# Kernel tuning notes

Hardware: AMD Instinct MI355X
Metric: run time of the kernel (lower is better)

## Reference

```python
"""Hybrid bidirectional encoder layer (Hymba-style parallel head groups), run on two request batches with shared weights.

Each layer (sandwich RMSNorm around both sub-layers):
  h   = RMSNorm_pre(x)
  p   = h @ W_in  -> [q | k | v | gmlp_u | gmlp_v]   (one combined input projection)
  A   = windowed GQA (+-128 tokens, learned per-head sink logit, partial rotary theta=5e5)
  G   = chunked gMLP spatial gating: u * (W_s LN(v) + b_s), 128x128 W_s per channel group
  m   = concat(RMSNorm(A), RMSNorm(G)) @ W_o          (one output projection)
  x   = x + RMSNorm_post(m)
  f   = SiLU(dw3(gate)) * dw3(up) @ W_down, dw3 = centred depthwise conv width 3
  x   = x + RMSNorm_post2(f)

Inputs:  x_prompt (BATCH, SEQ, D_MODEL), x_sample (DEC_BATCH, DEC_SEQ, D_MODEL), weights stacked over DEPTH.
Outputs: (y_prompt (BATCH, SEQ, D_MODEL), y_sample (DEC_BATCH, DEC_SEQ, D_MODEL)).
"""
import jax, jax.numpy as jnp
from jax import lax

D_MODEL = 1024
BATCH = 4
SEQ = 8192
DEPTH = 1
DEC_BATCH = 16
DEC_SEQ = 4096

D_MIX = D_MODEL
D_ATTN = D_MIX // 2
D_GMLP = D_MIX - D_ATTN
HEAD_DIM = 64
N_Q_HEADS = D_ATTN // HEAD_DIM
N_KV_HEADS = 2
Q_PER_KV = N_Q_HEADS // N_KV_HEADS
ROT_DIM = HEAD_DIM // 4
ROPE_THETA = 500000.0
WINDOW = 128
BLOCK = 128
N_GMLP_GROUPS = 8
GMLP_GROUP_DIM = D_GMLP // N_GMLP_GROUPS
CHUNK = 128
D_FF = 2816
CONV_W = 3
EPS = 1e-6
D_Q = N_Q_HEADS * HEAD_DIM
D_KV = N_KV_HEADS * HEAD_DIM
D_IN_PROJ = D_Q + 2 * D_KV + 2 * D_GMLP


def _rmsnorm(x, g):
    xf = x.astype(jnp.float32)
    y = xf * lax.rsqrt(jnp.mean(xf * xf, axis=-1, keepdims=True) + EPS)
    return (y * g.astype(jnp.float32)).astype(x.dtype)


def _layernorm(x, g, b):
    xf = x.astype(jnp.float32)
    mu = jnp.mean(xf, axis=-1, keepdims=True)
    var = jnp.mean(jnp.square(xf - mu), axis=-1, keepdims=True)
    y = (xf - mu) * lax.rsqrt(var + EPS)
    return (y * g.astype(jnp.float32) + b.astype(jnp.float32)).astype(x.dtype)


def _partial_rope(x):
    L = x.shape[1]
    half = ROT_DIM // 2
    inv_freq = ROPE_THETA ** (-jnp.arange(0, ROT_DIM, 2, dtype=jnp.float32) / ROT_DIM)
    ang = jnp.arange(L, dtype=jnp.float32)[:, None] * inv_freq[None, :]
    cos = jnp.cos(ang)[None, :, None, :]
    sin = jnp.sin(ang)[None, :, None, :]
    xr = x[..., :ROT_DIM].astype(jnp.float32)
    x1, x2 = xr[..., :half], xr[..., half:]
    rot = jnp.concatenate([x1 * cos - x2 * sin, x2 * cos + x1 * sin], axis=-1)
    return jnp.concatenate([rot.astype(x.dtype), x[..., ROT_DIM:]], axis=-1)


def _windowed_gqa(q, k, v, sink):
    B, L = q.shape[0], q.shape[1]
    nb = L // BLOCK
    qb = q.reshape(B, nb, BLOCK, N_KV_HEADS, Q_PER_KV, HEAD_DIM)
    pad = ((0, 0), (1, 1), (0, 0), (0, 0), (0, 0))
    kp = jnp.pad(k.reshape(B, nb, BLOCK, N_KV_HEADS, HEAD_DIM), pad)
    vp = jnp.pad(v.reshape(B, nb, BLOCK, N_KV_HEADS, HEAD_DIM), pad)
    kb = jnp.concatenate([kp[:, :-2], kp[:, 1:-1], kp[:, 2:]], axis=2)
    vb = jnp.concatenate([vp[:, :-2], vp[:, 1:-1], vp[:, 2:]], axis=2)
    scale = HEAD_DIM ** -0.5
    scores = jnp.einsum('bnqkgd,bnskd->bnkgqs', qb, kb,
                        preferred_element_type=jnp.float32) * scale
    a = jnp.arange(BLOCK)[:, None]
    s = jnp.arange(3 * BLOCK)[None, :]
    band = jnp.abs(s - BLOCK - a) <= WINDOW
    kpos = jnp.arange(nb)[:, None] * BLOCK - BLOCK + jnp.arange(3 * BLOCK)[None, :]
    inside = (kpos >= 0) & (kpos < L)
    mask = band[None, :, :] & inside[:, None, :]
    scores = jnp.where(mask[None, :, None, None, :, :], scores, jnp.finfo(jnp.float32).min)
    sink_b = jnp.broadcast_to(sink.astype(jnp.float32).reshape(1, 1, N_KV_HEADS, Q_PER_KV, 1, 1),
                              scores.shape[:-1] + (1,))
    p = jax.nn.softmax(jnp.concatenate([scores, sink_b], axis=-1), axis=-1)[..., :-1]
    out = jnp.einsum('bnkgqs,bnskd->bnqkgd', p.astype(v.dtype), vb)
    return out.reshape(B, L, D_ATTN)


def _chunked_gmlp(u, v, ln_g, ln_b, w_s, b_s):
    B, L = u.shape[0], u.shape[1]
    nc = L // CHUNK
    u = jax.nn.gelu(u, approximate=False)
    v = _layernorm(jax.nn.gelu(v, approximate=False), ln_g, ln_b)
    vc = v.reshape(B, nc, CHUNK, N_GMLP_GROUPS, GMLP_GROUP_DIM)
    sg = jnp.einsum('gij,bcjgd->bcigd', w_s, vc) + b_s.T[None, None, :, :, None]
    out = u.reshape(B, nc, CHUNK, N_GMLP_GROUPS, GMLP_GROUP_DIM) * sg
    return out.reshape(B, L, D_GMLP)


def _dwconv3(h, w, b):
    hp = jnp.pad(h, ((0, 0), (1, 1), (0, 0)))
    return hp[:, :-2] * w[0] + hp[:, 1:-1] * w[1] + hp[:, 2:] * w[2] + b


def _layer(x, norm_mix_pre, w_in, attn_sink, gmlp_ln_g, gmlp_ln_b, gmlp_w_s, gmlp_b_s,
           out_norm_attn, out_norm_gmlp, w_o, norm_mix_post, norm_ffn_pre, w_ffn_in,
           conv_w, conv_b, w_ffn_out, norm_ffn_post):
    B, L, _ = x.shape
    h = _rmsnorm(x, norm_mix_pre)
    p = h @ w_in
    o1 = D_Q
    o2 = o1 + D_KV
    o3 = o2 + D_KV
    o4 = o3 + D_GMLP
    q = _partial_rope(p[..., :o1].reshape(B, L, N_Q_HEADS, HEAD_DIM))
    k = _partial_rope(p[..., o1:o2].reshape(B, L, N_KV_HEADS, HEAD_DIM))
    v = p[..., o2:o3].reshape(B, L, N_KV_HEADS, HEAD_DIM)
    attn = _windowed_gqa(q, k, v, attn_sink)
    gm = _chunked_gmlp(p[..., o3:o4], p[..., o4:], gmlp_ln_g, gmlp_ln_b, gmlp_w_s, gmlp_b_s)
    mixed = jnp.concatenate([_rmsnorm(attn, out_norm_attn), _rmsnorm(gm, out_norm_gmlp)], axis=-1)
    x = x + _rmsnorm(mixed @ w_o, norm_mix_post)
    h = _rmsnorm(x, norm_ffn_pre)
    up = _dwconv3(h @ w_ffn_in, conv_w, conv_b)
    f = jax.nn.silu(up[..., :D_FF]) * up[..., D_FF:]
    x = x + _rmsnorm(f @ w_ffn_out, norm_ffn_post)
    return x


def _trunk(x, norm_mix_pre, w_in, attn_sink, gmlp_ln_g, gmlp_ln_b, gmlp_w_s, gmlp_b_s,
           out_norm_attn, out_norm_gmlp, w_o, norm_mix_post, norm_ffn_pre, w_ffn_in,
           conv_w, conv_b, w_ffn_out, norm_ffn_post):
    for l in range(DEPTH):
        x = _layer(x, norm_mix_pre[l], w_in[l], attn_sink[l], gmlp_ln_g[l], gmlp_ln_b[l],
                   gmlp_w_s[l], gmlp_b_s[l], out_norm_attn[l], out_norm_gmlp[l], w_o[l],
                   norm_mix_post[l], norm_ffn_pre[l], w_ffn_in[l], conv_w[l], conv_b[l],
                   w_ffn_out[l], norm_ffn_post[l])
    return x


def setup_inputs(seed: int = 0) -> dict:
    key = jax.random.key(seed)
    ks = jax.random.split(key, 20)
    f32 = jnp.float32

    def nrm(k, shape, scale):
        return jax.random.normal(k, shape, f32) * scale

    def gain(k, shape):
        return 1.0 + 0.05 * jax.random.normal(k, shape, f32)

    return {
        "x_prompt": nrm(ks[0], (BATCH, SEQ, D_MODEL), 1.0),
        "x_sample": nrm(ks[1], (DEC_BATCH, DEC_SEQ, D_MODEL), 1.0),
        "norm_mix_pre": gain(ks[2], (DEPTH, D_MODEL)),
        "w_in": nrm(ks[3], (DEPTH, D_MODEL, D_IN_PROJ), D_MODEL ** -0.5),
        "attn_sink": nrm(ks[4], (DEPTH, N_Q_HEADS), 0.5),
        "gmlp_ln_g": gain(ks[5], (DEPTH, D_GMLP)),
        "gmlp_ln_b": nrm(ks[6], (DEPTH, D_GMLP), 0.02),
        "gmlp_w_s": nrm(ks[7], (DEPTH, N_GMLP_GROUPS, CHUNK, CHUNK), CHUNK ** -0.5),
        "gmlp_b_s": 1.0 + nrm(ks[8], (DEPTH, N_GMLP_GROUPS, CHUNK), 0.02),
        "out_norm_attn": gain(ks[9], (DEPTH, D_ATTN)),
        "out_norm_gmlp": gain(ks[10], (DEPTH, D_GMLP)),
        "w_o": nrm(ks[11], (DEPTH, D_MIX, D_MODEL), D_MIX ** -0.5),
        "norm_mix_post": gain(ks[12], (DEPTH, D_MODEL)),
        "norm_ffn_pre": gain(ks[13], (DEPTH, D_MODEL)),
        "w_ffn_in": nrm(ks[14], (DEPTH, D_MODEL, 2 * D_FF), D_MODEL ** -0.5),
        "conv_w": nrm(ks[15], (DEPTH, CONV_W, 2 * D_FF), CONV_W ** -0.5),
        "conv_b": nrm(ks[16], (DEPTH, 2 * D_FF), 0.02),
        "w_ffn_out": nrm(ks[17], (DEPTH, D_FF, D_MODEL), D_FF ** -0.5),
        "norm_ffn_post": gain(ks[18], (DEPTH, D_MODEL)),
    }


def reference(x_prompt, x_sample, norm_mix_pre, w_in, attn_sink, gmlp_ln_g, gmlp_ln_b,
              gmlp_w_s, gmlp_b_s, out_norm_attn, out_norm_gmlp, w_o, norm_mix_post,
              norm_ffn_pre, w_ffn_in, conv_w, conv_b, w_ffn_out, norm_ffn_post):
    y_prompt = _trunk(x_prompt, norm_mix_pre, w_in, attn_sink, gmlp_ln_g, gmlp_ln_b,
                      gmlp_w_s, gmlp_b_s, out_norm_attn, out_norm_gmlp, w_o, norm_mix_post,
                      norm_ffn_pre, w_ffn_in, conv_w, conv_b, w_ffn_out, norm_ffn_post)
    y_sample = _trunk(x_sample, norm_mix_pre, w_in, attn_sink, gmlp_ln_g, gmlp_ln_b,
                      gmlp_w_s, gmlp_b_s, out_norm_attn, out_norm_gmlp, w_o, norm_mix_post,
                      norm_ffn_pre, w_ffn_in, conv_w, conv_b, w_ffn_out, norm_ffn_post)
    return (y_prompt, y_sample)
```

## Files before the change

### kernel.hip

```cpp
#include <hip/hip_runtime.h>
#include <hip/hip_cooperative_groups.h>
#include <cstdio>
#include <cstdint>
namespace cg = cooperative_groups;
namespace pg8 {
#define PG8_LAS __attribute__((address_space(3)))
typedef unsigned short bf16_t;
typedef short bf16x8 __attribute__((ext_vector_type(8)));
typedef float f32x4 __attribute__((ext_vector_type(4)));
typedef unsigned u32x4 __attribute__((ext_vector_type(4)));
constexpr int BM = 256, BK = 64, HALF = 128, HTB = HALF * BK * 2  , STAGE_BYTES = 8 * HTB, NXCD = 8, WGM = 8;

__host__ __device__ __forceinline__ int lds_byte(int r, int c) { const int st = (r >> 4) * 2 + (c >> 5), rr = r & 15, cc = c & 31, ob = rr * 64 + cc * 2; return st * 1024 + (ob ^ (((ob >> 9) & 1) << 5)); }
__host__ __device__ __forceinline__ void stage_rc(int b, int& R, int& C) { const int st = b / 1024, sb = b % 1024, swz = sb ^ (((sb >> 9) & 1) << 5); R = (st >> 1) * 16 + swz / 64; C = (st & 1) * 32 + (swz % 64) / 2; }
__host__ __device__ __forceinline__ int perm32(int rho) { const int n = rho >> 4, i = rho & 15; return 8 * (i >> 2) + 4 * n + (i & 3); }

struct Unit { int pm, pn; };
struct Gemm { const bf16_t* A; const bf16_t* Bt; int M, N, K; int a_wrs = 64, a_hrows = 128, a_trows = 256; };

struct StaticOrder {
    int nM, nN, nwg, G, c;
    __host__ __device__ void init(int M, int N, int G_, int c_) { nM = M / BM; nN = N / BM; nwg = nM * nN; G = G_; c = c_; }
    __host__ __device__ bool next(int i, Unit& u) const {
        const long L = (long)i * G + c; if (L >= nwg) return false;
        int wgid = (int)L; { const int q = nwg / NXCD, r = nwg % NXCD, xcd = wgid % NXCD, off = wgid / NXCD; wgid = (xcd < r ? xcd * (q + 1) : r * (q + 1) + (xcd - r) * q) + off; }
        const int nig = WGM * nN, gid = wgid / nig, fm = gid * WGM, gsz = (nM - fm) < WGM ? (nM - fm) : WGM;
        u.pm = fm + ((wgid % nig) % gsz); u.pn = (wgid % nig) / gsz; return true;
    }
    __device__ __forceinline__ void a_ready(const Unit&) const {}
    __device__ __forceinline__ void done(const Unit&) const {}
};

__device__ __forceinline__ unsigned cvt_pk_bf16(float lo, float hi) { unsigned r; asm volatile("v_cvt_pk_bf16_f32 %0, %1, %2" : "=v"(r) : "v"(lo), "v"(hi)); return r; }
typedef float f32x2 __attribute__((ext_vector_type(2)));
__device__ __forceinline__ f32x2 gelu_pk(f32x2 v) {
    const f32x2 av = __builtin_elementwise_abs(v), d = av * 0.2316418882f + 1.0f;
    f32x2 t; t.x = __builtin_amdgcn_rcpf(d.x); t.y = __builtin_amdgcn_rcpf(d.y);
    f32x2 q = t * 0.5307027145f + (-0.7265760135f); q = q * t + 0.7107068705f; q = q * t + (-0.142248368f); q = q * t + 0.127414796f; q = q * t;
    const f32x2 s = (v * v) * (-0.72134752044f);
    f32x2 e; e.x = __builtin_amdgcn_exp2f(s.x); e.y = __builtin_amdgcn_exp2f(s.y);
    const f32x2 m = v * (q * e), r = v - m;
// ... 11 lines not shown
#pragma unroll
        for (int bj = 0; bj < 2; ++bj)
#pragma unroll
            for (int n = 0; n < 2; ++n) bv[bj][n] = bias ? *(const f32x4*)(bias + bcol0 + bj * HALF + 4 * n) : (f32x4){0.f, 0.f, 0.f, 0.f};
#pragma unroll
        for (int ai = 0; ai < 2; ++ai)
#pragma unroll
            for (int m = 0; m < 4; ++m) { bf16_t* rowp = base + (size_t)(row0 + ai * HALF + m * 16) * ldc + col0;
#pragma unroll
                for (int bj = 0; bj < 2; ++bj) { f32x4 v0 = acc[ai][bj][m][0] + bv[bj][0], v1 = acc[ai][bj][m][1] + bv[bj][1];
                    if (ACT == 1) { f32x2 a = gelu_pk((f32x2){v0[0], v0[1]}), b = gelu_pk((f32x2){v0[2], v0[3]}), c = gelu_pk((f32x2){v1[0], v1[1]}), d = gelu_pk((f32x2){v1[2], v1[3]});
                        v0 = (f32x4){a.x, a.y, b.x, b.y}; v1 = (f32x4){c.x, c.y, d.x, d.y}; }
                    v0 = v0 * sc; v1 = v1 * sc; u32x4 w; w.x = cvt_pk_bf16(v0[0], v0[1]); w.y = cvt_pk_bf16(v0[2], v0[3]); w.z = cvt_pk_bf16(v1[0], v1[1]); w.w = cvt_pk_bf16(v1[2], v1[3]);
                    *(u32x4*)(rowp + bj * HALF) = w; } }
    }
};
template <class Epi, class Sched, bool ALIGN_EPI = false, bool SP2 = false>
__device__ __forceinline__ void gemm_phase(PG8_LAS unsigned char* lds, const Gemm g, const Sched& S, const Epi& E) {
    const int tid = threadIdx.x, wid = __builtin_amdgcn_readfirstlane(tid >> 6), lane = tid & 63, wr = wid >> 2, wc = wid & 3, fr = lane & 15, fq = lane >> 4;
    const int K = g.K, nt = K / BK;
    unsigned voffA[2], voffB[2];
#pragma unroll
    for (int i = 0; i < 2; ++i) { int R, C; stage_rc(tid * 16 + i * 8192, R, C); const int Rb = Epi::PERM ? ((R & ~31) + perm32(R & 31)) : R;
        voffA[i] = (unsigned)(((R >> 6) * g.a_wrs + (R & 63)) * K + C) * 2u; voffB[i] = (unsigned)(Rb * K + C) * 2u; }
    const size_t kstep = (size_t)(BK * 2);
    const size_t hstep = (size_t)HALF * K * 2;
    const size_t tstep = 2 * hstep;
    const size_t hstepA = (size_t)g.a_hrows * K * 2, tstepA = (size_t)g.a_trows * K * 2;
    const unsigned ldsw = (unsigned)wid * 1024u;
    const int aoff = lds_byte(wr * 64 + fr, fq * 8), boff = lds_byte(wc * 32 + fr, fq * 8);
#define PG8_SA(b, h) (((b) * 2 + (h)) * HTB)
#define PG8_SB(b, h) ((4 + (b) * 2 + (h)) * HTB)
#define PG8_STAGE(bufoff, gbase, voff) do { _Pragma("unroll") for (int _i = 0; _i < 2; ++_i) \
        __builtin_amdgcn_global_load_lds((const unsigned*)((const char*)(gbase) + (voff)[_i]), (PG8_LAS unsigned*)(lds + (bufoff) + ldsw + _i * 8192), 16, 0, 0); } while (0)
#define PG8_LDA(dst, b, h) do { _Pragma("unroll") for (int m = 0; m < 4; ++m) _Pragma("unroll") for (int k = 0; k < 2; ++k) dst[m][k] = *(const PG8_LAS bf16x8*)(lds + PG8_SA(b, h) + aoff + m * 2048 + k * 1024); } while (0)
#define PG8_LDB(dst, b, h) do { _Pragma("unroll") for (int n = 0; n < 2; ++n) _Pragma("unroll") for (int k = 0; k < 2; ++k) dst[n][k] = *(const PG8_LAS bf16x8*)(lds + PG8_SB(b, h) + boff + n * 2048 + k * 1024); } while (0)
#define PG8_MMA(ai, bj, At, Bt) do { __builtin_amdgcn_s_setprio(1); _Pragma("unroll") for (int m = 0; m < 4; ++m) _Pragma("unroll") for (int n = 0; n < 2; ++n) _Pragma("unroll") for (int k = 0; k < 2; ++k) \
        acc[ai][bj][m][n] = __builtin_amdgcn_mfma_f32_16x16x32_bf16(Bt[n][k], At[m][k], acc[ai][bj][m][n], 0, 0, 0); __builtin_amdgcn_s_setprio(0); } while (0)
#define PG8_WAIT_V(n) asm volatile("s_waitcnt vmcnt(" #n ")" ::: "memory")
#define PG8_WAIT_L(n) asm volatile("s_waitcnt lgkmcnt(" #n ")" ::: "memory")
#define PG8_BAR __builtin_amdgcn_s_barrier()
#define PG8_SCHED __builtin_amdgcn_sched_barrier(0)
    Unit cur, nxt; int ui = 0;
    if (!S.next(0, cur)) return;
    f32x4 acc[2][2][4][2];
#pragma unroll
    for (int a = 0; a < 2; ++a)
// ... 68 lines not shown
#pragma unroll
                    for (int n = 0; n < 2; ++n) acc[a][b][m][n] = (f32x4){0.f, 0.f, 0.f, 0.f};
        cur = nxt; cA = nA; cB = nB; ++ui;
        if constexpr (ALIGN_EPI) { if (wr == 1) PG8_BAR; }
    }
    PG8_WAIT_V(0);
    if constexpr (!ALIGN_EPI) { if (wr == 0) PG8_BAR; }
    PG8_BAR;
    if constexpr (Epi::AFTER_DRAIN) { E.fused(acc, cur, wr, wc, fr, fq, lds, wid, lane); S.done(cur); }
#undef PG8_SA
#undef PG8_SB
#undef PG8_STAGE
#undef PG8_LDA
#undef PG8_LDB
#undef PG8_MMA
#undef PG8_WAIT_V
#undef PG8_WAIT_L
#undef PG8_BAR
#undef PG8_SCHED
}
}

namespace pg8 {
template <int CTRL> __device__ __forceinline__ float dpp0(float v) { return __int_as_float(__builtin_amdgcn_update_dpp(0, __float_as_int(v), CTRL, 0xf, 0xf, true)); }
struct EpiConvSilu {
    static constexpr bool PERM = true, AFTER_DRAIN = false;
    bf16_t* F; const float* cw; const float* cb; int dff, nrows, t1;
    template <bool MASKED>
    __device__ __forceinline__ void core(const f32x4 (&acc)[2][2][4][2], int t0, int i0, int ch0, int fr) const {
        f32x4 w0[2][2], w1[2][2], w2[2][2], bb[2][2];
#pragma unroll
        for (int bj = 0; bj < 2; ++bj)
#pragma unroll
            for (int n = 0; n < 2; ++n) { const int c = bj * dff + ch0 + 4 * n;
                w0[bj][n] = *(const f32x4*)(cw + c); w1[bj][n] = *(const f32x4*)(cw + 2 * dff + c); w2[bj][n] = *(const f32x4*)(cw + 4 * dff + c); bb[bj][n] = *(const f32x4*)(cb + c); }
#pragma unroll
        for (int ai = 0; ai < 2; ++ai)
#pragma unroll
            for (int m = 0; m < 4; ++m) {
                const int i = 64 * ai + 16 * m + fr, t = t0 + i;
                float ml = 1.f, mr = 1.f;
                if (MASKED) { ml = (i == i0) ? 0.f : 1.f; mr = (i == i0 - 1) ? 0.f : 1.f; }
                float cv[2][2][4];
#pragma unroll
                for (int bj = 0; bj < 2; ++bj)
#pragma unroll
                    for (int n = 0; n < 2; ++n)
#pragma unroll
                        for (int e = 0; e < 4; ++e) {
                            const float v = acc[ai][bj][m][n][e];
                            float wl = w0[bj][n][e], wr_ = w2[bj][n][e];
                            if (MASKED) { wl *= ml; wr_ *= mr; }
                            float c = __builtin_fmaf(w1[bj][n][e], v, bb[bj][n][e]);
                            c = __builtin_fmaf(wl, dpp0<0x111>(v), c);
                            c = __builtin_fmaf(wr_, dpp0<0x101>(v), c);
                            if (m > 0) c = __builtin_fmaf(wl, dpp0<0x10F>(acc[ai][bj][m - 1][n][e]), c);
                            else if (ai == 1) c = __builtin_fmaf(wl, dpp0<0x10F>(acc[0][bj][3][n][e]), c);
                            if (m < 3) c = __builtin_fmaf(wr_, dpp0<0x11F>(acc[ai][bj][m + 1][n][e]), c);
                            else if (ai == 0) c = __builtin_fmaf(wr_, dpp0<0x11F>(acc[1][bj][0][n][e]), c);
                            cv[bj][n][e] = c;
                        }
                float f[2][4];
#pragma unroll
                for (int n = 0; n < 2; ++n)
#pragma unroll
                    for (int e = 0; e < 4; ++e) { const float gte = cv[0][n][e]; const float sg = gte * __builtin_amdgcn_rcpf(1.0f + __builtin_amdgcn_exp2f(-1.4426950408889634f * gte)); f[n][e] = sg * cv[1][n][e]; }
                u32x4 o; o.x = cvt_pk_bf16(f[0][0], f[0][1]); o.y = cvt_pk_bf16(f[0][2], f[0][3]); o.z = cvt_pk_bf16(f[1][0], f[1][1]); o.w = cvt_pk_bf16(f[1][2], f[1][3]);
                const bool ok = (i >= 1) && (i <= 126) && (t < nrows);
                if (ok) *(u32x4*)(F + (size_t)t * dff + ch0) = o;
            }
    }
    __device__ __forceinline__ void operator()(const f32x4 (&acc)[2][2][4][2], const Unit& u, int wr, int wc, int fr, int fq) const {
        const int ch0 = u.pn * 128 + wc * 32 + 8 * fq, t0 = u.pm * 252 - 1 + wr * 126;
        const int s = (t0 + 4096) & ~4095, i0 = s - t0;
        const bool has = (i0 <= 127) && (s <= nrows) && (s >= t1 || (s & 8191) == 0);
        if (has) core<true>(acc, t0, i0, ch0, fr); else core<false>(acc, t0, i0, ch0, fr);
    }
};
}

constexpr int DM = 1024, T1 = 4 * 8192, T2 = 16 * 4096, TT = T1 + T2;
constexpr int L1 = 8192, L2 = 4096;
constexpr int NIN = 1792, DFF = 2816, NF1 = 2 * DFF;
constexpr int OQ = 0, OK_ = 512, OV = 640, OU = 768, OVG = 1280;
constexpr float EPS = 1e-6f;
constexpr int NTHR = 512;
typedef unsigned short bf16;
typedef short bf16x8 __attribute__((ext_vector_type(8)));
typedef float f32x4 __attribute__((ext_vector_type(4)));
typedef unsigned u32x4 __attribute__((ext_vector_type(4)));
typedef unsigned u32x2 __attribute__((ext_vector_type(2)));
#define LAS __attribute__((address_space(3)))

// ... 58 lines not shown
#pragma unroll
    for (int j = 0; j < 4; ++j) { const f32x4 gg = gr[64 * j]; u32x2 w; w.x = pk2(v[j].x * rstd * gg.x, v[j].y * rstd * gg.y); w.y = pk2(v[j].z * rstd * gg.z, v[j].w * rstd * gg.w); o8[64 * j] = w; }
}
__device__ __forceinline__ void phase_prologue(const Params& p, LAS unsigned char* lds) {
    const int tid = threadIdx.x, lane = tid & 63, wave = tid >> 6;
    LAS float* scr = (LAS float*)(lds + wave * 16384);
    const int gw = blockIdx.x * 8 + wave, NGW = gridDim.x * 8;
    bf16* WtIn = (bf16*)(p.ws + WS_WIN); bf16* WtO = (bf16*)(p.ws + WS_WO); bf16* WtF1 = (bf16*)(p.ws + WS_WF1); bf16* WtF2 = (bf16*)(p.ws + WS_WF2);
    constexpr int I_IN = (DM / 64) * (NIN / 32), I_O = (DM / 64) * (DM / 32), I_F1 = (DM / 64) * (NF1 / 32), I_F2 = (DFF / 64) * (DM / 32);
    constexpr int NITEMS = I_IN + I_O + I_F1 + I_F2;
    for (int it = gw; it < NITEMS; it += NGW) {
        int r = it;
        if (r < I_IN) { transpose_item<false>(p.w_in, DM, NIN, WtIn, scr, r, lane); continue; } r -= I_IN;
        if (r < I_O) { transpose_item<false>(p.w_o, DM, DM, WtO, scr, r, lane); continue; } r -= I_O;
        if (r < I_F1) { transpose_item<true>(p.w_f1, DM, NF1, WtF1, scr, r, lane); continue; } r -= I_F1;
        transpose_item<false>(p.w_f2, DFF, DM, WtF2, scr, r, lane);
    }
    const int gt = blockIdx.x * NTHR + tid, NGT = gridDim.x * NTHR;
    bf16* WsB = (bf16*)(p.ws + WS_WS);
    for (int i = gt; i < 8 * 128 * 128; i += NGT) WsB[i] = (bf16)f2bf(p.w_s[i]);
    float* rope = (float*)(p.ws + WS_ROPE);
    for (int i = gt; i < 8192 * 8; i += NGT) { const int pos = i >> 3, j = i & 7; const float inv = powf(500000.0f, -(float)(2 * j) / 16.0f); const float ang = (float)pos * inv; float sn, cs; sincosf(ang, &sn, &cs); rope[2 * i] = cs; rope[2 * i + 1] = sn; }
    bf16* XN = (bf16*)(p.ws + WS_R0);
    for (int m = gw; m < TT; m += NGW) rms_row_to_bf16(xrow(p, m), p.g_mix_pre, XN + (size_t)m * DM, lane);
}

__device__ __forceinline__ void phase_e1(const Params& p) {
    bf16* P = (bf16*)(p.ws + WS_R1); const float* rope = (const float*)(p.ws + WS_ROPE);
    const size_t gt = (size_t)blockIdx.x * NTHR + threadIdx.x, NGT = (size_t)gridDim.x * NTHR;
    for (size_t i = gt; i < (size_t)TT * 80; i += NGT) {
        const int r = (int)(i / 80), e = (int)(i % 80), hh = e >> 3, j = e & 7; const int pos = r & (seqlen(r) - 1);
        bf16* q = P + (size_t)r * NIN + hh * 64 + j; const float x1 = bf2f(q[0]), x2 = bf2f(q[8]);
        const float cs = rope[(pos * 8 + j) * 2], sn = rope[(pos * 8 + j) * 2 + 1];
        q[0] = (bf16)f2bf(x1 * cs - x2 * sn); q[8] = (bf16)f2bf(x2 * cs + x1 * sn);
    }
    for (size_t i = gt; i < (size_t)TT * 1024; i += NGT) {
        const int r = (int)(i >> 10), c = (int)(i & 1023); bf16* q = P + (size_t)r * NIN + OU + c; q[0] = (bf16)f2bf(gelu_exact(bf2f(q[0])));
    }
}
__device__ __forceinline__ void phase_attn_naive(const Params& p) {
    const bf16* P = (const bf16*)(p.ws + WS_R1); float* AT = (float*)(p.ws + WS_R2);
    const size_t gt = (size_t)blockIdx.x * NTHR + threadIdx.x, NGT = (size_t)gridDim.x * NTHR;
    for (size_t i = gt; i < (size_t)TT * 8; i += NGT) {
        const int h = (int)(i % 8); const int r = (int)(i / 8); const int L = seqlen(r), pos = r & (L - 1), kvh = h >> 2;
        float q[64], o[64];
        const bf16* qp = P + (size_t)r * NIN + h * 64;
#pragma unroll
// ... 203 lines not shown
#pragma unroll
            for (int r = 0; r < 16; ++r) acc[r] = 0.f;
#pragma unroll
            for (int ks = 0; ks < 8; ++ks) { const LAS unsigned* ap = (const LAS unsigned*)(lds + (64 * g + 32 * db + r32) * VNPITCH + (16 * ks + 8 * h) * 2);
                const u32x4 av = (u32x4){ap[0], ap[1], ap[2], ap[3]}; acc = __builtin_amdgcn_mfma_f32_32x32x16_bf16(__builtin_bit_cast(bf16x8, av), bfr[ks], acc, 0, 0, 0); }
            const bf16* up = P + (size_t)row * NIN + OU + 64 * g + 32 * db + 4 * h; bf16* op = MIX + (size_t)row * DM + 512 + 64 * g + 32 * db + 4 * h;
#pragma unroll
            for (int gq = 0; gq < 4; ++gq) { const u32x2 uu = *(const u32x2*)(up + 8 * gq);
                const float o0 = __uint_as_float(uu.x << 16) * (acc[4 * gq] + bsv), o1 = __uint_as_float(uu.x & 0xffff0000u) * (acc[4 * gq + 1] + bsv);
                const float o2 = __uint_as_float(uu.y << 16) * (acc[4 * gq + 2] + bsv), o3 = __uint_as_float(uu.y & 0xffff0000u) * (acc[4 * gq + 3] + bsv);
                ss += (o0 * o0 + o1 * o1) + (o2 * o2 + o3 * o3);
                u32x2 wv; wv.x = pk2(o0, o1); wv.y = pk2(o2, o3); *(u32x2*)(op + 8 * gq) = wv; }
        }
        ss += __shfl_xor(ss, 32);
        if (h == 0) ssq[g * 128 + 32 * ib + r32] = ss;
    }
    mix_normalize(MIX + (size_t)rb * DM + 512, p.g_gmlp, lds, tid);
}
__device__ __forceinline__ void phase_mixer(const Params& p, LAS unsigned char* lds) {
    for (int u = blockIdx.x; u < TT / 128; u += gridDim.x) attn_unit(p, lds, u);
    for (int u = blockIdx.x; u < TT / 128; u += gridDim.x) gmlp_unit(p, lds, u);
    __syncthreads();
}
__device__ __forceinline__ void phase_r3(const Params& p) {
    const bf16* M = (const bf16*)(p.ws + WS_R1); bf16* H2 = (bf16*)(p.ws + WS_R0);
    const int lane = threadIdx.x & 63, gw = blockIdx.x * 8 + (threadIdx.x >> 6), NGW = gridDim.x * 8;
    for (int r = gw; r < TT; r += NGW) {
        const f32x4* xr = (const f32x4*)xrow(p, r) + lane; const u32x2* mr = (const u32x2*)(M + (size_t)r * DM) + lane;
        f32x4 mv[4], xv[4]; float s = 0.f;
#pragma unroll
        for (int j = 0; j < 4; ++j) { const u32x2 w = mr[64 * j]; mv[j] = (f32x4){__uint_as_float(w.x << 16), __uint_as_float(w.x & 0xffff0000u), __uint_as_float(w.y << 16), __uint_as_float(w.y & 0xffff0000u)};
            xv[j] = xr[64 * j]; s += (mv[j].x * mv[j].x + mv[j].y * mv[j].y) + (mv[j].z * mv[j].z + mv[j].w * mv[j].w); }
        const float rstd = 1.f / sqrtf(wave_sum(s) * (1.f / DM) + EPS); float s2 = 0.f;
        f32x4* orow = (f32x4*)(p.out + (size_t)r * DM) + lane;
#pragma unroll
        for (int j = 0; j < 4; ++j) { const f32x4 g = ((const f32x4*)p.g_mix_post)[lane + 64 * j]; xv[j] = xv[j] + mv[j] * rstd * g; orow[64 * j] = xv[j];
            s2 += (xv[j].x * xv[j].x + xv[j].y * xv[j].y) + (xv[j].z * xv[j].z + xv[j].w * xv[j].w); }
        const float rstd2 = 1.f / sqrtf(wave_sum(s2) * (1.f / DM) + EPS);
        u32x2* o8 = (u32x2*)(H2 + (size_t)r * DM) + lane;
#pragma unroll
        for (int j = 0; j < 4; ++j) { const f32x4 g = ((const f32x4*)p.g_ffn_pre)[lane + 64 * j]; u32x2 w; w.x = pk2(xv[j].x * rstd2 * g.x, xv[j].y * rstd2 * g.y); w.y = pk2(xv[j].z * rstd2 * g.z, xv[j].w * rstd2 * g.w); o8[64 * j] = w; }
    }
}
constexpr int ZCH = 16384;
__device__ __forceinline__ void phase_conv_naive(const Params& p, int chunk) {
    const bf16* Z = (const bf16*)(p.ws + WS_R1); bf16* F = (bf16*)(p.ws + WS_F);
    const size_t gt = (size_t)blockIdx.x * NTHR + threadIdx.x, NGT = (size_t)gridDim.x * NTHR;
    for (size_t idx = gt; idx < (size_t)ZCH * DFF; idx += NGT) {
        const int c = (int)(idx % DFF), lr = (int)(idx / DFF), r = chunk * ZCH + lr; const int L = seqlen(r), pos = r & (L - 1);
        const int cg_ = (c >> 7) * 256 + (c & 127), cu = cg_ + 128;
        const bf16* z = Z + (size_t)lr * NF1;
        const bool hl = pos > 0, hr = pos < L - 1;
        const float g0 = hl ? bf2f(z[cg_ - NF1]) : 0.f, g1 = bf2f(z[cg_]), g2 = hr ? bf2f(z[cg_ + NF1]) : 0.f;
        const float u0 = hl ? bf2f(z[cu - NF1]) : 0.f, u1 = bf2f(z[cu]), u2 = hr ? bf2f(z[cu + NF1]) : 0.f;
        const float* cw = p.conv_w;
        const float gg = g0 * cw[c] + g1 * cw[NF1 + c] + g2 * cw[2 * NF1 + c] + p.conv_b[c];
        const float uu = u0 * cw[DFF + c] + u1 * cw[NF1 + DFF + c] + u2 * cw[2 * NF1 + DFF + c] + p.conv_b[DFF + c];
        const float sl = gg / (1.0f + __expf(-gg));
        F[(size_t)r * DFF + c] = (bf16)f2bf(sl * uu);
    }
}
__device__ __forceinline__ void phase_r6(const Params& p) {
    const bf16* Y = (const bf16*)(p.ws + WS_R0);
    const int lane = threadIdx.x & 63, gw = blockIdx.x * 8 + (threadIdx.x >> 6), NGW = gridDim.x * 8;
    for (int r = gw; r < TT; r += NGW) {
        const u32x2* mr = (const u32x2*)(Y + (size_t)r * DM) + lane; f32x4* orow = (f32x4*)(p.out + (size_t)r * DM) + lane;
        f32x4 mv[4], xv[4]; float s = 0.f;
#pragma unroll
        for (int j = 0; j < 4; ++j) { const u32x2 w = mr[64 * j]; mv[j] = (f32x4){__uint_as_float(w.x << 16), __uint_as_float(w.x & 0xffff0000u), __uint_as_float(w.y << 16), __uint_as_float(w.y & 0xffff0000u)};
            xv[j] = orow[64 * j]; s += (mv[j].x * mv[j].x + mv[j].y * mv[j].y) + (mv[j].z * mv[j].z + mv[j].w * mv[j].w); }
        const float rstd = 1.f / sqrtf(wave_sum(s) * (1.f / DM) + EPS);
#pragma unroll
        for (int j = 0; j < 4; ++j) { const f32x4 g = ((const f32x4*)p.g_ffn_post)[lane + 64 * j]; orow[64 * j] = xv[j] + mv[j] * rstd * g; }
    }
}

constexpr int LDS_BYTES = 147456;
template <class Epi>
__device__ __forceinline__ void run_gemm(LAS unsigned char* lds, const bf16* A, const bf16* Bt, int M, int N, int K, const Epi& E) {
    pg8::Gemm g{A, Bt, M, N, K}; pg8::StaticOrder S; S.init(M, N, (int)gridDim.x, (int)blockIdx.x);
    pg8::gemm_phase<Epi, pg8::StaticOrder, true, true>(lds, g, S, E);
}
constexpr int NPHASE = 22;
__global__ void __launch_bounds__(NTHR, 2) mega_fwd(Params p) {
    extern __shared__ __attribute__((aligned(16))) unsigned char lds_raw[];
    LAS unsigned char* lds = (LAS unsigned char*)lds_raw;
    cg::grid_group grid = cg::this_grid();
    unsigned char* ws = p.ws;
    const int lo = p.ph_lo, hi = p.ph_hi;
#define IN(k) (lo <= (k) && (k) < hi)
#define SEAM(k) do { if (IN(k) && IN((k) + 1)) grid.sync(); } while (0)
    if (IN(0)) phase_prologue(p, lds);
    SEAM(0);
    if (IN(1)) { pg8::EpiBf16<0> E{(bf16*)(ws + WS_R1), NIN, nullptr, 0, 0, 1.f}; run_gemm(lds, (const bf16*)(ws + WS_R0), (const bf16*)(ws + WS_WIN), TT, NIN, DM, E); }
    SEAM(1);
    if (IN(2)) phase_e1(p);
    SEAM(2);
#if defined(MIXER_NAIVE)
    if (IN(3)) { phase_attn_naive(p); phase_gmlp_stats(p); }
    SEAM(3);
    if (IN(4)) phase_gmlp_naive(p);
    SEAM(4);
    if (IN(5)) phase_mixnorm(p);
    SEAM(5);
#else
    if (IN(3)) phase_mixer(p, lds);
    if (IN(3) && IN(6)) grid.sync();
#endif
    if (IN(6)) { pg8::EpiBf16<0> E{(bf16*)(ws + WS_R1), DM, nullptr, 0, 0, 1.f}; run_gemm(lds, (const bf16*)(ws + WS_R0), (const bf16*)(ws + WS_WO), TT, DM, DM, E); }
    SEAM(6);
    if (IN(7)) phase_r3(p);
    SEAM(7);
#if defined(CONV_NAIVE)
    for (int c = 0; c < 6; ++c) {
        if (IN(8 + 2 * c)) { pg8::EpiBf16<0> E{(bf16*)(ws + WS_R1), NF1, nullptr, 0, 0, 1.f}; run_gemm(lds, (const bf16*)(ws + WS_R0) + (size_t)c * ZCH * DM, (const bf16*)(ws + WS_WF1), ZCH, NF1, DM, E); }
        SEAM(8 + 2 * c);
        if (IN(9 + 2 * c)) phase_conv_naive(p, c);
        SEAM(9 + 2 * c);
    }
#else
    if (IN(8)) { pg8::EpiConvSilu E{(bf16*)(ws + WS_F), p.conv_w, p.conv_b, DFF, TT, T1};
        pg8::Gemm g{(const bf16*)(ws + WS_R0) - DM, (const bf16*)(ws + WS_WF1), 391 * 256, NF1, DM, 126, 64, 252};
        pg8::StaticOrder S; S.init(391 * 256, NF1, (int)gridDim.x, (int)blockIdx.x);
        pg8::gemm_phase<pg8::EpiConvSilu, pg8::StaticOrder, true, true>(lds, g, S, E); }
    if (IN(8) && IN(20)) grid.sync();
#endif
    if (IN(20)) { pg8::EpiBf16<0> E{(bf16*)(ws + WS_R0), DM, nullptr, 0, 0, 1.f}; run_gemm(lds, (const bf16*)(ws + WS_F), (const bf16*)(ws + WS_WF2), TT, DM, DFF, E); }
    SEAM(20);
    if (IN(21)) phase_r6(p);
}

extern "C" void kernel_launch(void* const* d_in, const int* in_sizes, int n_in, void* d_out, int out_size, void* d_ws, size_t ws_size, hipStream_t stream) {
    static int grid = 0;
    if (grid == 0) {
        if (n_in != 19 || out_size != TT * DM || ws_size < WS_END) { fprintf(stderr, "kernel_launch: unexpected shapes n_in %d out %d ws %zu\n", n_in, out_size, ws_size); grid = -1; return; }
        int dev = 0, cus = 0, per_cu = 0;
        (void)hipGetDevice(&dev); (void)hipDeviceGetAttribute(&cus, hipDeviceAttributeMultiprocessorCount, dev);
        if (hipFuncSetAttribute((const void*)mega_fwd, hipFuncAttributeMaxDynamicSharedMemorySize, LDS_BYTES) != hipSuccess) { fprintf(stderr, "hipFuncSetAttribute failed\n"); grid = -1; return; }
        if (hipOccupancyMaxActiveBlocksPerMultiprocessor(&per_cu, (const void*)mega_fwd, NTHR, LDS_BYTES) != hipSuccess || per_cu < 1) { fprintf(stderr, "occupancy query: %d\n", per_cu); per_cu = 1; }
        (void)hipGetLastError();
        grid = cus * 1;
    }
    if (grid < 0) return;
    Params p{};
    p.xp = (const float*)d_in[0]; p.xs = (const float*)d_in[1]; p.g_mix_pre = (const float*)d_in[2]; p.w_in = (const float*)d_in[3]; p.sink = (const float*)d_in[4];
    p.ln_g = (const float*)d_in[5]; p.ln_b = (const float*)d_in[6]; p.w_s = (const float*)d_in[7]; p.b_s = (const float*)d_in[8]; p.g_attn = (const float*)d_in[9];
    p.g_gmlp = (const float*)d_in[10]; p.w_o = (const float*)d_in[11]; p.g_mix_post = (const float*)d_in[12]; p.g_ffn_pre = (const float*)d_in[13]; p.w_f1 = (const float*)d_in[14];
    p.conv_w = (const float*)d_in[15]; p.conv_b = (const float*)d_in[16]; p.w_f2 = (const float*)d_in[17]; p.g_ffn_post = (const float*)d_in[18];
    p.out = (float*)d_out; p.ws = (unsigned char*)d_ws;
#if defined(MULTI_LAUNCH)
// ... 9 lines not shown
```

Measured before the change: 3.646 ms.

## Fuse rope/GELU into in-proj epilogue, retile conv epilogue, batch row norms

Adds an in-projection GEMM epilogue that applies partial rotary embedding to q/k columns and GELU to gMLP columns. This removes the separate phase_e1 pass and one grid sync. The conv+SiLU epilogue gets a new A-row mapping (a_mode 1) so each lane handles 8 consecutive tokens, with DPP shifts only at the edges. The prologue RMSNorm, r3 and r6 now process 2-4 rows per wave to interleave the reductions, and PROBE_MASK timing hooks are added (off by default). The risk is correctness of the new row permutation and of the rope lane pairing.

```diff
diff --git a/kernel.hip b/kernel.hip
--- a/kernel.hip
+++ b/kernel.hip
@@ -3,6 +3,9 @@
 #include <cstdio>
 #include <cstdint>
 namespace cg = cooperative_groups;
+#ifndef PROBE_MASK
+#define PROBE_MASK 0
+#endif
 namespace pg8 {
 #define PG8_LAS __attribute__((address_space(3)))
 typedef unsigned short bf16_t;
@@ -16,7 +19,8 @@
 __host__ __device__ __forceinline__ int perm32(int rho) { const int n = rho >> 4, i = rho & 15; return 8 * (i >> 2) + 4 * n + (i & 3); }
 
 struct Unit { int pm, pn; };
-struct Gemm { const bf16_t* A; const bf16_t* Bt; int M, N, K; int a_wrs = 64, a_hrows = 128, a_trows = 256; };
+struct Gemm { const bf16_t* A; const bf16_t* Bt; int M, N, K; int a_wrs = 64, a_hrows = 128, a_trows = 256, a_mode = 0;
+    __device__ __forceinline__ int arow(int R) const { return a_mode == 0 ? (R >> 6) * a_wrs + (R & 63) : (R >> 6) * a_wrs + (R & 15) * 8 + ((R >> 4) & 3); } };
 
 struct StaticOrder {
     int nM, nN, nwg, G, c;
@@ -74,7 +78,7 @@
     unsigned voffA[2], voffB[2];
 #pragma unroll
     for (int i = 0; i < 2; ++i) { int R, C; stage_rc(tid * 16 + i * 8192, R, C); const int Rb = Epi::PERM ? ((R & ~31) + perm32(R & 31)) : R;
-        voffA[i] = (unsigned)(((R >> 6) * g.a_wrs + (R & 63)) * K + C) * 2u; voffB[i] = (unsigned)(Rb * K + C) * 2u; }
+        voffA[i] = (unsigned)(g.arow(R) * K + C) * 2u; voffB[i] = (unsigned)(Rb * K + C) * 2u; }
     const size_t kstep = (size_t)(BK * 2);
     const size_t hstep = (size_t)HALF * K * 2;
     const size_t tstep = 2 * hstep;
@@ -189,53 +193,83 @@
 }
 
 namespace pg8 {
+struct EpiInProj {
+    static constexpr bool PERM = true, AFTER_DRAIN = false;
+    bf16_t* O; int ldc; const float* rope; int t1;
+    __device__ __forceinline__ void operator()(const f32x4 (&acc)[2][2][4][2], const Unit& u, int wr, int wc, int fr, int fq) const {
+        const int row0 = u.pm * BM + wr * 64 + fr, col0 = u.pn * BM + wc * 32 + 8 * fq;
+        const bool gel = u.pn >= 3, ropew = (u.pn < 3) && ((wc & 1) == 0);
+#pragma unroll
+        for (int ai = 0; ai < 2; ++ai)
+#pragma unroll
+            for (int m = 0; m < 4; ++m) { const int row = row0 + ai * HALF + m * 16; bf16_t* rowp = O + (size_t)row * ldc + col0;
+#pragma unroll
+                for (int bj = 0; bj < 2; ++bj) { f32x4 v0 = acc[ai][bj][m][0], v1 = acc[ai][bj][m][1];
+                    if (gel) { f32x2 a = gelu_pk((f32x2){v0[0], v0[1]}), b = gelu_pk((f32x2){v0[2], v0[3]}), c = gelu_pk((f32x2){v1[0], v1[1]}), d = gelu_pk((f32x2){v1[2], v1[3]});
+                        v0 = (f32x4){a.x, a.y, b.x, b.y}; v1 = (f32x4){c.x, c.y, d.x, d.y}; }
+                    else if (ropew && !(u.pn == 2 && bj == 1)) {
+                        const int pos = row & ((row < t1 ? 8192 : 4096) - 1); const f32x4* rp = (const f32x4*)(rope + (size_t)pos * 16);
+                        const f32x4 r0 = rp[0], r1 = rp[1], r2 = rp[2], r3 = rp[3];
+                        f32x4 p0, p1;
+#pragma unroll
+                        for (int e = 0; e < 4; ++e) { p0[e] = __shfl_xor(v0[e], 16); p1[e] = __shfl_xor(v1[e], 16); }
+                        if (fq < 2) { const float sg = fq == 0 ? -1.f : 1.f;
+                            v0 = (f32x4){v0[0] * r0[0] + sg * p0[0] * r0[1], v0[1] * r0[2] + sg * p0[1] * r0[3], v0[2] * r1[0] + sg * p0[2] * r1[1], v0[3] * r1[2] + sg * p0[3] * r1[3]};
+                            v1 = (f32x4){v1[0] * r2[0] + sg * p1[0] * r2[1], v1[1] * r2[2] + sg * p1[1] * r2[3], v1[2] * r3[0] + sg * p1[2] * r3[1], v1[3] * r3[2] + sg * p1[3] * r3[3]}; }
+                    }
+                    u32x4 w; w.x = cvt_pk_bf16(v0[0], v0[1]); w.y = cvt_pk_bf16(v0[2], v0[3]); w.z = cvt_pk_bf16(v1[0], v1[1]); w.w = cvt_pk_bf16(v1[2], v1[3]);
+                    *(u32x4*)(rowp + bj * HALF) = w; } }
+    }
+};
+}
+
+namespace pg8 {
+typedef unsigned u32x2 __attribute__((ext_vector_type(2)));
 template <int CTRL> __device__ __forceinline__ float dpp0(float v) { return __int_as_float(__builtin_amdgcn_update_dpp(0, __float_as_int(v), CTRL, 0xf, 0xf, true)); }
+template <int CTRL> __device__ __forceinline__ f32x4 dpp0v(f32x4 v) { return (f32x4){dpp0<CTRL>(v[0]), dpp0<CTRL>(v[1]), dpp0<CTRL>(v[2]), dpp0<CTRL>(v[3])}; }
 struct EpiConvSilu {
     static constexpr bool PERM = true, AFTER_DRAIN = false;
     bf16_t* F; const float* cw; const float* cb; int dff, nrows, t1;
     template <bool MASKED>
     __device__ __forceinline__ void core(const f32x4 (&acc)[2][2][4][2], int t0, int i0, int ch0, int fr) const {
-        f32x4 w0[2][2], w1[2][2], w2[2][2], bb[2][2];
-#pragma unroll
-        for (int bj = 0; bj < 2; ++bj)
-#pragma unroll
-            for (int n = 0; n < 2; ++n) { const int c = bj * dff + ch0 + 4 * n;
-                w0[bj][n] = *(const f32x4*)(cw + c); w1[bj][n] = *(const f32x4*)(cw + 2 * dff + c); w2[bj][n] = *(const f32x4*)(cw + 4 * dff + c); bb[bj][n] = *(const f32x4*)(cb + c); }
-#pragma unroll
-        for (int ai = 0; ai < 2; ++ai)
-#pragma unroll
-            for (int m = 0; m < 4; ++m) {
-                const int i = 64 * ai + 16 * m + fr, t = t0 + i;
-                float ml = 1.f, mr = 1.f;
-                if (MASKED) { ml = (i == i0) ? 0.f : 1.f; mr = (i == i0 - 1) ? 0.f : 1.f; }
-                float cv[2][2][4];
-#pragma unroll
-                for (int bj = 0; bj < 2; ++bj)
-#pragma unroll
-                    for (int n = 0; n < 2; ++n)
-#pragma unroll
-                        for (int e = 0; e < 4; ++e) {
-                            const float v = acc[ai][bj][m][n][e];
-                            float wl = w0[bj][n][e], wr_ = w2[bj][n][e];
-                            if (MASKED) { wl *= ml; wr_ *= mr; }
-                            float c = __builtin_fmaf(w1[bj][n][e], v, bb[bj][n][e]);
-                            c = __builtin_fmaf(wl, dpp0<0x111>(v), c);
-                            c = __builtin_fmaf(wr_, dpp0<0x101>(v), c);
-                            if (m > 0) c = __builtin_fmaf(wl, dpp0<0x10F>(acc[ai][bj][m - 1][n][e]), c);
-                            else if (ai == 1) c = __builtin_fmaf(wl, dpp0<0x10F>(acc[0][bj][3][n][e]), c);
-                            if (m < 3) c = __builtin_fmaf(wr_, dpp0<0x11F>(acc[ai][bj][m + 1][n][e]), c);
-                            else if (ai == 0) c = __builtin_fmaf(wr_, dpp0<0x11F>(acc[1][bj][0][n][e]), c);
-                            cv[bj][n][e] = c;
-                        }
-                float f[2][4];
-#pragma unroll
-                for (int n = 0; n < 2; ++n)
-#pragma unroll
-                    for (int e = 0; e < 4; ++e) { const float gte = cv[0][n][e]; const float sg = gte * __builtin_amdgcn_rcpf(1.0f + __builtin_amdgcn_exp2f(-1.4426950408889634f * gte)); f[n][e] = sg * cv[1][n][e]; }
-                u32x4 o; o.x = cvt_pk_bf16(f[0][0], f[0][1]); o.y = cvt_pk_bf16(f[0][2], f[0][3]); o.z = cvt_pk_bf16(f[1][0], f[1][1]); o.w = cvt_pk_bf16(f[1][2], f[1][3]);
-                const bool ok = (i >= 1) && (i <= 126) && (t < nrows);
-                if (ok) *(u32x4*)(F + (size_t)t * dff + ch0) = o;
+        u32x2 pkd[2][8];
+#pragma unroll
+        for (int n = 0; n < 2; ++n) {
+            f32x4 w0[2], w1[2], w2[2], bb[2], zp[2], zn[2];
+#pragma unroll
+            for (int bj = 0; bj < 2; ++bj) { const int c = bj * dff + ch0 + 4 * n;
+                w0[bj] = *(const f32x4*)(cw + c); w1[bj] = *(const f32x4*)(cw + 2 * dff + c); w2[bj] = *(const f32x4*)(cw + 4 * dff + c); bb[bj] = *(const f32x4*)(cb + c);
+                zp[bj] = dpp0v<0x111>(acc[1][bj][3][n]);
+                zn[bj] = dpp0v<0x101>(acc[0][bj][0][n]); }
+#pragma unroll
+            for (int k = 0; k < 8; ++k) {
+                f32x4 cvv[2];
+#pragma unroll
+                for (int bj = 0; bj < 2; ++bj) {
+                    const f32x4 z = acc[k >> 2][bj][k & 3][n];
+                    f32x4 zl = k == 0 ? zp[bj] : acc[((k + 7) >> 2) & 1][bj][(k + 7) & 3][n];
+                    f32x4 zr = k == 7 ? zn[bj] : acc[((k + 1) >> 2) & 1][bj][(k + 1) & 3][n];
+                    if (MASKED) { const int i = 8 * fr + k; const float ml = (i == i0) ? 0.f : 1.f, mr = (i == i0 - 1) ? 0.f : 1.f; zl = zl * ml; zr = zr * mr; }
+                    cvv[bj] = w0[bj] * zl + (w2[bj] * zr + (w1[bj] * z + bb[bj]));
+                }
+                const f32x4 gte = cvv[0]; const f32x4 x = gte * (-1.4426950408889634f); f32x4 d;
+#pragma unroll
+                for (int e = 0; e < 4; ++e) d[e] = __builtin_amdgcn_exp2f(x[e]);
+                d = d + 1.0f;
+#pragma unroll
+                for (int e = 0; e < 4; ++e) d[e] = __builtin_amdgcn_rcpf(d[e]);
+                const f32x4 f = (gte * d) * cvv[1];
+                pkd[n][k].x = cvt_pk_bf16(f[0], f[1]); pkd[n][k].y = cvt_pk_bf16(f[2], f[3]);
+                if (k & 1) __builtin_amdgcn_sched_barrier(0);
             }
+        }
+#pragma unroll
+        for (int k = 0; k < 8; ++k) {
+            const u32x4 o = (u32x4){pkd[0][k].x, pkd[0][k].y, pkd[1][k].x, pkd[1][k].y};
+            const int i = 8 * fr + k, t = t0 + i;
+            const bool ok = (i >= 1) && (i <= 126) && (t < nrows);
+            if (ok) *(u32x4*)(F + (size_t)t * dff + ch0) = o;
+        }
     }
     __device__ __forceinline__ void operator()(const f32x4 (&acc)[2][2][4][2], const Unit& u, int wr, int wc, int fr, int fq) const {
         const int ch0 = u.pn * 128 + wc * 32 + 8 * fq, t0 = u.pm * 252 - 1 + wr * 126;
@@ -340,7 +374,26 @@
     float* rope = (float*)(p.ws + WS_ROPE);
     for (int i = gt; i < 8192 * 8; i += NGT) { const int pos = i >> 3, j = i & 7; const float inv = powf(500000.0f, -(float)(2 * j) / 16.0f); const float ang = (float)pos * inv; float sn, cs; sincosf(ang, &sn, &cs); rope[2 * i] = cs; rope[2 * i + 1] = sn; }
     bf16* XN = (bf16*)(p.ws + WS_R0);
-    for (int m = gw; m < TT; m += NGW) rms_row_to_bf16(xrow(p, m), p.g_mix_pre, XN + (size_t)m * DM, lane);
+    for (int m0 = gw * 4; m0 < TT; m0 += NGW * 4) {
+        const f32x4* xr = (const f32x4*)xrow(p, m0) + lane; f32x4 v[4][4]; float sq[4];
+#pragma unroll
+        for (int k = 0; k < 4; ++k)
+#pragma unroll
+            for (int j = 0; j < 4; ++j) v[k][j] = xr[k * (DM / 4) + 64 * j];
+#pragma unroll
+        for (int k = 0; k < 4; ++k) { float s = 0.f;
+#pragma unroll
+            for (int j = 0; j < 4; ++j) s += (v[k][j].x * v[k][j].x + v[k][j].y * v[k][j].y) + (v[k][j].z * v[k][j].z + v[k][j].w * v[k][j].w);
+            sq[k] = s; }
+#pragma unroll
+        for (int o = 1; o < 64; o <<= 1) {
+#pragma unroll
+            for (int k = 0; k < 4; ++k) sq[k] += __shfl_xor(sq[k], o); }
+#pragma unroll
+        for (int k = 0; k < 4; ++k) { const float rstd = 1.f / sqrtf(sq[k] * (1.f / DM) + EPS); u32x2* o8 = (u32x2*)(XN + (size_t)(m0 + k) * DM) + lane;
+#pragma unroll
+            for (int j = 0; j < 4; ++j) { const f32x4 gg = ((const f32x4*)p.g_mix_pre)[lane + 64 * j]; u32x2 w; w.x = pk2(v[k][j].x * rstd * gg.x, v[k][j].y * rstd * gg.y); w.y = pk2(v[k][j].z * rstd * gg.z, v[k][j].w * rstd * gg.w); o8[64 * j] = w; } }
+    }
 }
 
 __device__ __forceinline__ void phase_e1(const Params& p) {
@@ -590,24 +643,39 @@
     for (int u = blockIdx.x; u < TT / 128; u += gridDim.x) gmlp_unit(p, lds, u);
     __syncthreads();
 }
+__device__ __forceinline__ f32x4 bfx4(u32x2 w) { return (f32x4){__uint_as_float(w.x << 16), __uint_as_float(w.x & 0xffff0000u), __uint_as_float(w.y << 16), __uint_as_float(w.y & 0xffff0000u)}; }
+__device__ __forceinline__ float sq4(f32x4 v) { return (v.x * v.x + v.y * v.y) + (v.z * v.z + v.w * v.w); }
 __device__ __forceinline__ void phase_r3(const Params& p) {
     const bf16* M = (const bf16*)(p.ws + WS_R1); bf16* H2 = (bf16*)(p.ws + WS_R0);
     const int lane = threadIdx.x & 63, gw = blockIdx.x * 8 + (threadIdx.x >> 6), NGW = gridDim.x * 8;
-    for (int r = gw; r < TT; r += NGW) {
-        const f32x4* xr = (const f32x4*)xrow(p, r) + lane; const u32x2* mr = (const u32x2*)(M + (size_t)r * DM) + lane;
-        f32x4 mv[4], xv[4]; float s = 0.f;
-#pragma unroll
-        for (int j = 0; j < 4; ++j) { const u32x2 w = mr[64 * j]; mv[j] = (f32x4){__uint_as_float(w.x << 16), __uint_as_float(w.x & 0xffff0000u), __uint_as_float(w.y << 16), __uint_as_float(w.y & 0xffff0000u)};
-            xv[j] = xr[64 * j]; s += (mv[j].x * mv[j].x + mv[j].y * mv[j].y) + (mv[j].z * mv[j].z + mv[j].w * mv[j].w); }
-        const float rstd = 1.f / sqrtf(wave_sum(s) * (1.f / DM) + EPS); float s2 = 0.f;
-        f32x4* orow = (f32x4*)(p.out + (size_t)r * DM) + lane;
-#pragma unroll
-        for (int j = 0; j < 4; ++j) { const f32x4 g = ((const f32x4*)p.g_mix_post)[lane + 64 * j]; xv[j] = xv[j] + mv[j] * rstd * g; orow[64 * j] = xv[j];
-            s2 += (xv[j].x * xv[j].x + xv[j].y * xv[j].y) + (xv[j].z * xv[j].z + xv[j].w * xv[j].w); }
-        const float rstd2 = 1.f / sqrtf(wave_sum(s2) * (1.f / DM) + EPS);
-        u32x2* o8 = (u32x2*)(H2 + (size_t)r * DM) + lane;
-#pragma unroll
-        for (int j = 0; j < 4; ++j) { const f32x4 g = ((const f32x4*)p.g_ffn_pre)[lane + 64 * j]; u32x2 w; w.x = pk2(xv[j].x * rstd2 * g.x, xv[j].y * rstd2 * g.y); w.y = pk2(xv[j].z * rstd2 * g.z, xv[j].w * rstd2 * g.w); o8[64 * j] = w; }
+    constexpr int NR = 2;
+    for (int r0 = gw * NR; r0 < TT; r0 += NGW * NR) {
+        const f32x4* xr = (const f32x4*)xrow(p, r0) + lane; const u32x2* mr = (const u32x2*)(M + (size_t)r0 * DM) + lane;
+        f32x4 mv[NR][4], xv[NR][4]; float s[NR], s2[NR];
+#pragma unroll
+        for (int k = 0; k < NR; ++k)
+#pragma unroll
+            for (int j = 0; j < 4; ++j) { xv[k][j] = xr[k * (DM / 4) + 64 * j]; mv[k][j] = bfx4(mr[k * (DM / 4) + 64 * j]); }
+#pragma unroll
+        for (int k = 0; k < NR; ++k) { s[k] = 0.f;
+#pragma unroll
+            for (int j = 0; j < 4; ++j) s[k] += sq4(mv[k][j]); }
+#pragma unroll
+        for (int o = 1; o < 64; o <<= 1) {
+#pragma unroll
+            for (int k = 0; k < NR; ++k) s[k] += __shfl_xor(s[k], o); }
+#pragma unroll
+        for (int k = 0; k < NR; ++k) { const float rstd = 1.f / sqrtf(s[k] * (1.f / DM) + EPS); s2[k] = 0.f; f32x4* orow = (f32x4*)(p.out + (size_t)(r0 + k) * DM) + lane;
+#pragma unroll
+            for (int j = 0; j < 4; ++j) { const f32x4 g = ((const f32x4*)p.g_mix_post)[lane + 64 * j]; xv[k][j] = xv[k][j] + mv[k][j] * rstd * g; orow[64 * j] = xv[k][j]; s2[k] += sq4(xv[k][j]); } }
+#pragma unroll
+        for (int o = 1; o < 64; o <<= 1) {
+#pragma unroll
+            for (int k = 0; k < NR; ++k) s2[k] += __shfl_xor(s2[k], o); }
+#pragma unroll
+        for (int k = 0; k < NR; ++k) { const float rstd2 = 1.f / sqrtf(s2[k] * (1.f / DM) + EPS); u32x2* o8 = (u32x2*)(H2 + (size_t)(r0 + k) * DM) + lane;
+#pragma unroll
+            for (int j = 0; j < 4; ++j) { const f32x4 g = ((const f32x4*)p.g_ffn_pre)[lane + 64 * j]; u32x2 w; w.x = pk2(xv[k][j].x * rstd2 * g.x, xv[k][j].y * rstd2 * g.y); w.y = pk2(xv[k][j].z * rstd2 * g.z, xv[k][j].w * rstd2 * g.w); o8[64 * j] = w; } }
     }
 }
 constexpr int ZCH = 16384;
@@ -631,15 +699,26 @@
 __device__ __forceinline__ void phase_r6(const Params& p) {
     const bf16* Y = (const bf16*)(p.ws + WS_R0);
     const int lane = threadIdx.x & 63, gw = blockIdx.x * 8 + (threadIdx.x >> 6), NGW = gridDim.x * 8;
-    for (int r = gw; r < TT; r += NGW) {
-        const u32x2* mr = (const u32x2*)(Y + (size_t)r * DM) + lane; f32x4* orow = (f32x4*)(p.out + (size_t)r * DM) + lane;
-        f32x4 mv[4], xv[4]; float s = 0.f;
-#pragma unroll
-        for (int j = 0; j < 4; ++j) { const u32x2 w = mr[64 * j]; mv[j] = (f32x4){__uint_as_float(w.x << 16), __uint_as_float(w.x & 0xffff0000u), __uint_as_float(w.y << 16), __uint_as_float(w.y & 0xffff0000u)};
-            xv[j] = orow[64 * j]; s += (mv[j].x * mv[j].x + mv[j].y * mv[j].y) + (mv[j].z * mv[j].z + mv[j].w * mv[j].w); }
-        const float rstd = 1.f / sqrtf(wave_sum(s) * (1.f / DM) + EPS);
-#pragma unroll
-        for (int j = 0; j < 4; ++j) { const f32x4 g = ((const f32x4*)p.g_ffn_post)[lane + 64 * j]; orow[64 * j] = xv[j] + mv[j] * rstd * g; }
+    constexpr int NR = 2;
+    for (int r0 = gw * NR; r0 < TT; r0 += NGW * NR) {
+        const u32x2* mr = (const u32x2*)(Y + (size_t)r0 * DM) + lane; f32x4* orow = (f32x4*)(p.out + (size_t)r0 * DM) + lane;
+        f32x4 mv[NR][4], xv[NR][4]; float s[NR];
+#pragma unroll
+        for (int k = 0; k < NR; ++k)
+#pragma unroll
+            for (int j = 0; j < 4; ++j) { xv[k][j] = orow[k * (DM / 4) + 64 * j]; mv[k][j] = bfx4(mr[k * (DM / 4) + 64 * j]); }
+#pragma unroll
+        for (int k = 0; k < NR; ++k) { s[k] = 0.f;
+#pragma unroll
+            for (int j = 0; j < 4; ++j) s[k] += sq4(mv[k][j]); }
+#pragma unroll
+        for (int o = 1; o < 64; o <<= 1) {
+#pragma unroll
+            for (int k = 0; k < NR; ++k) s[k] += __shfl_xor(s[k], o); }
+#pragma unroll
+        for (int k = 0; k < NR; ++k) { const float rstd = 1.f / sqrtf(s[k] * (1.f / DM) + EPS);
+#pragma unroll
+            for (int j = 0; j < 4; ++j) { const f32x4 g = ((const f32x4*)p.g_ffn_post)[lane + 64 * j]; orow[k * (DM / 4) + 64 * j] = xv[k][j] + mv[k][j] * rstd * g; } }
     }
 }
 
@@ -659,11 +738,18 @@
 #define IN(k) (lo <= (k) && (k) < hi)
 #define SEAM(k) do { if (IN(k) && IN((k) + 1)) grid.sync(); } while (0)
     if (IN(0)) phase_prologue(p, lds);
+    if constexpr ((PROBE_MASK >> 0) & 1) { grid.sync(); if (IN(0)) phase_prologue(p, lds); }
     SEAM(0);
+#if defined(E1_NAIVE)
     if (IN(1)) { pg8::EpiBf16<0> E{(bf16*)(ws + WS_R1), NIN, nullptr, 0, 0, 1.f}; run_gemm(lds, (const bf16*)(ws + WS_R0), (const bf16*)(ws + WS_WIN), TT, NIN, DM, E); }
     SEAM(1);
     if (IN(2)) phase_e1(p);
     SEAM(2);
+#else
+    if (IN(1)) { pg8::EpiInProj E{(bf16*)(ws + WS_R1), NIN, (const float*)(ws + WS_ROPE), T1}; run_gemm(lds, (const bf16*)(ws + WS_R0), (const bf16*)(ws + WS_WIN), TT, NIN, DM, E); }
+    if constexpr ((PROBE_MASK >> 1) & 1) { grid.sync(); if (IN(1)) { pg8::EpiInProj E{(bf16*)(ws + WS_R1), NIN, (const float*)(ws + WS_ROPE), T1}; run_gemm(lds, (const bf16*)(ws + WS_R0), (const bf16*)(ws + WS_WIN), TT, NIN, DM, E); } }
+    if (IN(1) && IN(3)) grid.sync();
+#endif
 #if defined(MIXER_NAIVE)
     if (IN(3)) { phase_attn_naive(p); phase_gmlp_stats(p); }
     SEAM(3);
@@ -673,11 +759,14 @@
     SEAM(5);
 #else
     if (IN(3)) phase_mixer(p, lds);
+    if constexpr ((PROBE_MASK >> 2) & 1) { grid.sync(); if (IN(3)) phase_mixer(p, lds); }
     if (IN(3) && IN(6)) grid.sync();
 #endif
     if (IN(6)) { pg8::EpiBf16<0> E{(bf16*)(ws + WS_R1), DM, nullptr, 0, 0, 1.f}; run_gemm(lds, (const bf16*)(ws + WS_R0), (const bf16*)(ws + WS_WO), TT, DM, DM, E); }
+    if constexpr ((PROBE_MASK >> 3) & 1) { grid.sync(); if (IN(6)) { pg8::EpiBf16<0> E{(bf16*)(ws + WS_R1), DM, nullptr, 0, 0, 1.f}; run_gemm(lds, (const bf16*)(ws + WS_R0), (const bf16*)(ws + WS_WO), TT, DM, DM, E); } }
     SEAM(6);
     if (IN(7)) phase_r3(p);
+    if constexpr ((PROBE_MASK >> 4) & 1) { grid.sync(); if (IN(7)) phase_r3(p); }
     SEAM(7);
 #if defined(CONV_NAIVE)
     for (int c = 0; c < 6; ++c) {
@@ -688,12 +777,17 @@
     }
 #else
     if (IN(8)) { pg8::EpiConvSilu E{(bf16*)(ws + WS_F), p.conv_w, p.conv_b, DFF, TT, T1};
-        pg8::Gemm g{(const bf16*)(ws + WS_R0) - DM, (const bf16*)(ws + WS_WF1), 391 * 256, NF1, DM, 126, 64, 252};
+        pg8::Gemm g{(const bf16*)(ws + WS_R0) - DM, (const bf16*)(ws + WS_WF1), 391 * 256, NF1, DM, 126, 4, 252, 1};
         pg8::StaticOrder S; S.init(391 * 256, NF1, (int)gridDim.x, (int)blockIdx.x);
         pg8::gemm_phase<pg8::EpiConvSilu, pg8::StaticOrder, true, true>(lds, g, S, E); }
+    if constexpr ((PROBE_MASK >> 5) & 1) { grid.sync(); if (IN(8)) { pg8::EpiConvSilu E{(bf16*)(ws + WS_F), p.conv_w, p.conv_b, DFF, TT, T1};
+        pg8::Gemm g{(const bf16*)(ws + WS_R0) - DM, (const bf16*)(ws + WS_WF1), 391 * 256, NF1, DM, 126, 4, 252, 1};
+        pg8::StaticOrder S; S.init(391 * 256, NF1, (int)gridDim.x, (int)blockIdx.x);
+        pg8::gemm_phase<pg8::EpiConvSilu, pg8::StaticOrder, true, true>(lds, g, S, E); } }
     if (IN(8) && IN(20)) grid.sync();
 #endif
     if (IN(20)) { pg8::EpiBf16<0> E{(bf16*)(ws + WS_R0), DM, nullptr, 0, 0, 1.f}; run_gemm(lds, (const bf16*)(ws + WS_F), (const bf16*)(ws + WS_WF2), TT, DM, DFF, E); }
+    if constexpr ((PROBE_MASK >> 6) & 1) { grid.sync(); if (IN(20)) { pg8::EpiBf16<0> E{(bf16*)(ws + WS_R0), DM, nullptr, 0, 0, 1.f}; run_gemm(lds, (const bf16*)(ws + WS_F), (const bf16*)(ws + WS_WF2), TT, DM, DFF, E); } }
     SEAM(20);
     if (IN(21)) phase_r6(p);
 }
```

Result: faster. 3.043 ms (-16.6%).
